# Performance work log

Hardware: AMD Instinct MI355X
Metric: run time of the kernel (lower is better)

Reference implementation:

```python
import jax, jax.numpy as jnp
from jax import lax
import numpy as np

D_MODEL = 2048
BATCH = 4
SEQ = 4096
DEPTH = 1

HEAD_DIM = 128
Q_BLOCK = 128
A_Q_HEADS = 8
A_KV_HEADS = 2
A_REP = A_Q_HEADS // A_KV_HEADS
ROPE_THETA = 10000.0
ROPE_AXIS_DIM = HEAD_DIM // 2
GRID_W = 64
B_WINDOWS = (128, 512, 2048)
B_DILATIONS = (1, 4, 16)
B_GROUPS = 3
B_HEADS_PER_GROUP = 4
B_HEADS = B_GROUPS * B_HEADS_PER_GROUP
B_SIDE = B_WINDOWS[0] // (2 * B_DILATIONS[0])
A_Q_W = A_Q_HEADS * HEAD_DIM
A_KV_W = A_KV_HEADS * HEAD_DIM
B_W = B_HEADS * HEAD_DIM
IN_WIDTHS = (A_Q_W, A_KV_W, A_KV_W, B_W, B_W, B_W, D_MODEL, D_MODEL)
IN_TOTAL = A_Q_W + 2 * A_KV_W + 3 * B_W + 2 * D_MODEL
A_OUT_W = A_Q_W
B_OUT_W = B_HEADS_PER_GROUP * HEAD_DIM
FFN_HIDDEN = -(-8 * D_MODEL // (3 * 256)) * 256
ALPHA = (2.0 * DEPTH) ** 0.25
BETA = (8.0 * DEPTH) ** -0.25
RMS_EPS = 1e-6
LN_EPS = 1e-5


def _layer_norm(x, g, b):
    x32 = x.astype(jnp.float32)
    mu = jnp.mean(x32, axis=-1, keepdims=True)
    var = jnp.mean(jnp.square(x32 - mu), axis=-1, keepdims=True)
    y = (x32 - mu) * lax.rsqrt(var + LN_EPS) * g.astype(jnp.float32) + b.astype(jnp.float32)
    return y.astype(x.dtype)


def _rms_norm(x, g):
    x32 = x.astype(jnp.float32)
    y = x32 * lax.rsqrt(jnp.mean(jnp.square(x32), axis=-1, keepdims=True) + RMS_EPS)
    return (y * g.astype(jnp.float32)).astype(x.dtype)


def _axial_rope_tables(seq_len):
    rows = seq_len // GRID_W
    row_id = jnp.broadcast_to(jnp.arange(rows)[:, None], (rows, GRID_W)).reshape(-1)
    col_id = jnp.broadcast_to(jnp.arange(GRID_W)[None, :], (rows, GRID_W)).reshape(-1)
    n_freq = ROPE_AXIS_DIM // 2
    freqs = ROPE_THETA ** (-jnp.arange(n_freq, dtype=jnp.float32) / n_freq)
    ang_r = row_id.astype(jnp.float32)[:, None] * freqs[None, :]
    ang_c = col_id.astype(jnp.float32)[:, None] * freqs[None, :]
    return (jnp.cos(ang_r), jnp.sin(ang_r), jnp.cos(ang_c), jnp.sin(ang_c))


def _rotate_half(xh, cos, sin):
    x1, x2 = jnp.split(xh, 2, axis=-1)
    c = cos[None, :, None, :]
    s = sin[None, :, None, :]
    return jnp.concatenate([x1 * c - x2 * s, x2 * c + x1 * s], axis=-1)


def _apply_axial_rope(x, tabs):
    cos_r, sin_r, cos_c, sin_c = tabs
    xr = _rotate_half(x[..., :ROPE_AXIS_DIM], cos_r, sin_r)
    xc = _rotate_half(x[..., ROPE_AXIS_DIM:], cos_c, sin_c)
    return jnp.concatenate([xr, xc], axis=-1).astype(x.dtype)


def _gqa_blocks(q, k, v):
    bsz, seq_len = q.shape[0], q.shape[1]
    nb = seq_len // Q_BLOCK
    qb = q.reshape(bsz, nb, Q_BLOCK, A_KV_HEADS, A_REP, HEAD_DIM).swapaxes(0, 1)

    def one_block(qblk):
        s = jnp.einsum('bqgrd,bkgd->bgrqk', qblk, k, preferred_element_type=jnp.float32)
        p = jax.nn.softmax(s, axis=-1)
        return jnp.einsum('bgrqk,bkgd->bqgrd', p.astype(v.dtype), v)

    o = lax.map(one_block, qb)
    return o.swapaxes(0, 1).reshape(bsz, seq_len, A_OUT_W)


def _dilated_offsets():
    side = jnp.arange(-B_SIDE, B_SIDE + 1, dtype=jnp.int32)
    return jnp.stack([dil * side for dil in B_DILATIONS], axis=0)


def _alibi_slopes():
    i = jnp.arange(1, B_HEADS + 1, dtype=jnp.float32)
    return (2.0 ** (-8.0 * i / B_HEADS)).reshape(B_GROUPS, B_HEADS_PER_GROUP)


def _dilated_window_attention(q, k, v):
    bsz, seq_len = q.shape[0], q.shape[1]
    nb = seq_len // Q_BLOCK
    offs = _dilated_offsets()
    bias = -_alibi_slopes()[:, :, None] * jnp.abs(offs).astype(jnp.float32)[:, None, :]
    g_idx = jnp.arange(B_GROUPS)[None, :, None]

    def one_block(n):
        t = n * Q_BLOCK + jnp.arange(Q_BLOCK)
        pos = t[:, None, None] + offs[None, :, :]
        valid = (pos >= 0) & (pos < seq_len)
        pos_c = jnp.clip(pos, 0, seq_len - 1)
        qblk = lax.dynamic_slice_in_dim(q, n * Q_BLOCK, Q_BLOCK, axis=1)
        ks = k[:, pos_c, g_idx]
        vs = v[:, pos_c, g_idx]
        s = jnp.einsum('bqghd,bqgjhd->bqghj', qblk, ks, preferred_element_type=jnp.float32) + bias
        s = jnp.where(valid[None, :, :, None, :], s, -jnp.inf)
        lse = jax.nn.logsumexp(s, axis=-1, keepdims=True)
        p = jnp.exp(s - lse)
        o = jnp.einsum('bqghj,bqgjhd->bqghd', p.astype(v.dtype), vs)
        w = jax.nn.softmax(lse[..., 0], axis=2)
        return jnp.einsum('bqgh,bqghd->bqhd', w.astype(o.dtype), o)

    o = lax.map(one_block, jnp.arange(nb))
    return o.swapaxes(0, 1).reshape(bsz, seq_len, B_OUT_W)


def _hybrid_layer(x, w_in, b_gate, q_norm_a, k_norm_a, w_proj_a, w_proj_b, w_out,
                  ln1_g, ln1_b, w_ffn_gate, w_ffn_up, w_ffn_down, ln2_g, ln2_b, rope_tabs):
    bsz, seq_len, _ = x.shape
    scale = HEAD_DIM ** -0.5
    split_pts = [int(p) for p in np.cumsum(IN_WIDTHS)[:-1]]
    qa, ka, va, qb, kb, vb, ga, gb = jnp.split(x @ w_in, split_pts, axis=-1)
    qa = _apply_axial_rope(_rms_norm(qa.reshape(bsz, seq_len, A_Q_HEADS, HEAD_DIM), q_norm_a), rope_tabs)
    ka = _apply_axial_rope(_rms_norm(ka.reshape(bsz, seq_len, A_KV_HEADS, HEAD_DIM), k_norm_a), rope_tabs)
    va = va.reshape(bsz, seq_len, A_KV_HEADS, HEAD_DIM)
    out_a = _gqa_blocks(qa * scale, ka, va)
    shp = (bsz, seq_len, B_GROUPS, B_HEADS_PER_GROUP, HEAD_DIM)
    out_b = _dilated_window_attention(qb.reshape(shp) * scale, kb.reshape(shp), vb.reshape(shp))
    gate_a = jax.nn.sigmoid(ga + b_gate[0])
    gate_b = jax.nn.sigmoid(gb + b_gate[1])
    mixed = (gate_a * (out_a @ w_proj_a) + gate_b * (out_b @ w_proj_b)) @ w_out
    x = _layer_norm(ALPHA * x + mixed, ln1_g, ln1_b)
    h = jax.nn.silu(x @ w_ffn_gate) * (x @ w_ffn_up)
    x = _layer_norm(ALPHA * x + h @ w_ffn_down, ln2_g, ln2_b)
    return x


def setup_inputs(seed: int = 0) -> dict:
    key = jax.random.key(seed)
    ks = jax.random.split(key, 16)
    f32 = jnp.float32

    def nrm(k, shape, fan_in, s=1.0):
        return jax.random.normal(k, shape, f32) * (s * fan_in ** -0.5)

    col_scale = jnp.concatenate([jnp.full((w,), sc, f32) for w, sc in
                                 zip(IN_WIDTHS, (1.0, 1.0, BETA, 1.0, 1.0, BETA, 1.0, 1.0))])
    return {
        'x': jax.random.normal(ks[0], (BATCH, SEQ, D_MODEL), f32),
        'w_in': nrm(ks[1], (DEPTH, D_MODEL, IN_TOTAL), D_MODEL) * col_scale,
        'b_gate': 0.02 * jax.random.normal(ks[2], (DEPTH, 2, D_MODEL), f32),
        'q_norm_a': 1.0 + 0.02 * jax.random.normal(ks[3], (DEPTH, HEAD_DIM), f32),
        'k_norm_a': 1.0 + 0.02 * jax.random.normal(ks[4], (DEPTH, HEAD_DIM), f32),
        'w_proj_a': nrm(ks[5], (DEPTH, A_OUT_W, D_MODEL), A_OUT_W, BETA),
        'w_proj_b': nrm(ks[6], (DEPTH, B_OUT_W, D_MODEL), B_OUT_W, BETA),
        'w_out': nrm(ks[7], (DEPTH, D_MODEL, D_MODEL), D_MODEL, BETA),
        'ln1_g': 1.0 + 0.02 * jax.random.normal(ks[8], (DEPTH, D_MODEL), f32),
        'ln1_b': 0.02 * jax.random.normal(ks[9], (DEPTH, D_MODEL), f32),
        'w_ffn_gate': nrm(ks[10], (DEPTH, D_MODEL, FFN_HIDDEN), D_MODEL),
        'w_ffn_up': nrm(ks[11], (DEPTH, D_MODEL, FFN_HIDDEN), D_MODEL),
        'w_ffn_down': nrm(ks[12], (DEPTH, FFN_HIDDEN, D_MODEL), FFN_HIDDEN, BETA),
        'ln2_g': 1.0 + 0.02 * jax.random.normal(ks[13], (DEPTH, D_MODEL), f32),
        'ln2_b': 0.02 * jax.random.normal(ks[14], (DEPTH, D_MODEL), f32),
    }


def reference(x, w_in, b_gate, q_norm_a, k_norm_a, w_proj_a, w_proj_b, w_out,
              ln1_g, ln1_b, w_ffn_gate, w_ffn_up, w_ffn_down, ln2_g, ln2_b):
    rope_tabs = _axial_rope_tables(x.shape[1])
    for l in range(DEPTH):
        x = _hybrid_layer(x, w_in[l], b_gate[l], q_norm_a[l], k_norm_a[l], w_proj_a[l], w_proj_b[l],
                          w_out[l], ln1_g[l], ln1_b[l], w_ffn_gate[l], w_ffn_up[l], w_ffn_down[l],
                          ln2_g[l], ln2_b[l], rope_tabs)
    return x
```

## Files before the change

kernel.hip:

```cpp
#include <hip/hip_runtime.h>
#include <hip/hip_bf16.h>
#include <hip/hip_cooperative_groups.h>
#include <cstdio>
#include <cstdint>
#include <cmath>
namespace cg = cooperative_groups;
namespace pg8 {
#define PG8_LAS __attribute__((address_space(3)))
typedef unsigned short bf16_t;
typedef short bf16x8 __attribute__((ext_vector_type(8)));
typedef float f32x4 __attribute__((ext_vector_type(4)));
typedef unsigned u32x4 __attribute__((ext_vector_type(4)));
constexpr int BM = 256, BK = 64, HALF = 128, HTB = HALF * BK * 2  , STAGE_BYTES = 8 * HTB, NXCD = 8, WGM = 8;

__host__ __device__ __forceinline__ int lds_byte(int r, int c) { const int st = (r >> 4) * 2 + (c >> 5), rr = r & 15, cc = c & 31, ob = rr * 64 + cc * 2; return st * 1024 + (ob ^ (((ob >> 9) & 1) << 5)); }
__host__ __device__ __forceinline__ void stage_rc(int b, int& R, int& C) { const int st = b / 1024, sb = b % 1024, swz = sb ^ (((sb >> 9) & 1) << 5); R = (st >> 1) * 16 + swz / 64; C = (st & 1) * 32 + (swz % 64) / 2; }
__host__ __device__ __forceinline__ int perm32(int rho) { const int n = rho >> 4, i = rho & 15; return 8 * (i >> 2) + 4 * n + (i & 3); }

struct Unit { int pm, pn; };
struct Gemm { const bf16_t* A; const bf16_t* Bt; int M, N, K; };

struct StaticOrder {
    int nM, nN, nwg, G, c;
    __host__ __device__ void init(int M, int N, int G_, int c_) { nM = M / BM; nN = N / BM; nwg = nM * nN; G = G_; c = c_; }
    __host__ __device__ bool next(int i, Unit& u) const {
        const long L = (long)i * G + c; if (L >= nwg) return false;
        int wgid = (int)L; { const int q = nwg / NXCD, r = nwg % NXCD, xcd = wgid % NXCD, off = wgid / NXCD; wgid = (xcd < r ? xcd * (q + 1) : r * (q + 1) + (xcd - r) * q) + off; }
        const int nig = WGM * nN, gid = wgid / nig, fm = gid * WGM, gsz = (nM - fm) < WGM ? (nM - fm) : WGM;
        u.pm = fm + ((wgid % nig) % gsz); u.pn = (wgid % nig) / gsz; return true;
    }
    __device__ __forceinline__ void a_ready(const Unit&) const {}
    __device__ __forceinline__ void done(const Unit&) const {}
};

typedef float f32x2_t __attribute__((ext_vector_type(2))); typedef __bf16 bf16x2_t __attribute__((ext_vector_type(2)));
__device__ __forceinline__ unsigned cvt_pk_bf16(float lo, float hi) { f32x2_t v = {lo, hi}; bf16x2_t b = __builtin_convertvector(v, bf16x2_t); return __builtin_bit_cast(unsigned, b); }
typedef float f32x2 __attribute__((ext_vector_type(2)));
typedef unsigned u32x2 __attribute__((ext_vector_type(2)));
__device__ __forceinline__ float sigmoid_f(float x) { return __builtin_amdgcn_rcpf(1.0f + __builtin_amdgcn_exp2f(-1.4426950408889634f * x)); }
__device__ __forceinline__ float bf_lo(unsigned w) { return __uint_as_float(w << 16); }
__device__ __forceinline__ float bf_hi(unsigned w) { return __uint_as_float(w & 0xffff0000u); }

struct EpiQKVG {
    static constexpr bool PERM = true, AFTER_DRAIN = false;
    bf16_t* QKV; bf16_t* G; const float* bgate;
    __device__ __forceinline__ void operator()(const f32x4 (&acc)[2][2][4][2], const Unit& u, int wr, int wc, int fr, int fq) const {
        const int row0 = u.pm * BM + wr * 64 + fr;
        if (u.pn < 24) {
            const int col0 = u.pn * BM + wc * 32 + 8 * fq;
#pragma unroll
            for (int ai = 0; ai < 2; ++ai)
#pragma unroll
                for (int m = 0; m < 4; ++m) { bf16_t* rowp = QKV + (size_t)(row0 + ai * HALF + m * 16) * 6144 + col0;
#pragma unroll
                    for (int bj = 0; bj < 2; ++bj) { const f32x4 v0 = acc[ai][bj][m][0], v1 = acc[ai][bj][m][1];
                        u32x4 w; w.x = cvt_pk_bf16(v0[0], v0[1]); w.y = cvt_pk_bf16(v0[2], v0[3]); w.z = cvt_pk_bf16(v1[0], v1[1]); w.w = cvt_pk_bf16(v1[2], v1[3]);
                        *(u32x4*)(rowp + bj * HALF) = w; } }
        } else {
            const int col0 = (u.pn - 24) * BM + wc * 32 + 8 * fq;
            f32x4 bv[2][2];
#pragma unroll
            for (int bj = 0; bj < 2; ++bj)
#pragma unroll
                for (int n = 0; n < 2; ++n) bv[bj][n] = *(const f32x4*)(bgate + col0 + bj * HALF + 4 * n);
#pragma unroll
            for (int ai = 0; ai < 2; ++ai)
#pragma unroll
                for (int m = 0; m < 4; ++m) { bf16_t* rowp = G + (size_t)(row0 + ai * HALF + m * 16) * 4096 + col0;
#pragma unroll
                    for (int bj = 0; bj < 2; ++bj) { f32x4 v0 = acc[ai][bj][m][0] + bv[bj][0], v1 = acc[ai][bj][m][1] + bv[bj][1];
#pragma unroll
                        for (int e = 0; e < 4; ++e) { v0[e] = sigmoid_f(v0[e]); v1[e] = sigmoid_f(v1[e]); }
                        u32x4 w; w.x = cvt_pk_bf16(v0[0], v0[1]); w.y = cvt_pk_bf16(v0[2], v0[3]); w.z = cvt_pk_bf16(v1[0], v1[1]); w.w = cvt_pk_bf16(v1[2], v1[3]);
                        *(u32x4*)(rowp + bj * HALF) = w; } }
        }
    }
};

struct EpiGateA {
    static constexpr bool PERM = false, AFTER_DRAIN = false;
    float* T; const bf16_t* G;
    __device__ __forceinline__ void operator()(const f32x4 (&acc)[2][2][4][2], const Unit& u, int wr, int wc, int fr, int fq) const {
        const int row0 = u.pm * BM + wr * 64 + fr, col0 = u.pn * BM + wc * 32 + 4 * fq;
#pragma unroll
        for (int ai = 0; ai < 2; ++ai)
#pragma unroll
            for (int m = 0; m < 4; ++m) { const size_t r = (size_t)(row0 + ai * HALF + m * 16);
#pragma unroll
                for (int bj = 0; bj < 2; ++bj)
#pragma unroll
                    for (int n = 0; n < 2; ++n) { const int c = col0 + bj * HALF + n * 16;
                        const u32x2 g = *(const u32x2*)(G + r * 4096 + c); const f32x4 a = acc[ai][bj][m][n];
                        f32x4 o; o[0] = a[0] * bf_lo(g.x); o[1] = a[1] * bf_hi(g.x); o[2] = a[2] * bf_lo(g.y); o[3] = a[3] * bf_hi(g.y);
                        *(f32x4*)(T + r * 2048 + c) = o; }
                if (m & 1) asm volatile("" ::: "memory"); }
    }
};

struct EpiGateB {
    static constexpr bool PERM = true, AFTER_DRAIN = false;
    const float* T; const bf16_t* G; bf16_t* MP;
    __device__ __forceinline__ void operator()(const f32x4 (&acc)[2][2][4][2], const Unit& u, int wr, int wc, int fr, int fq) const {
        const int row0 = u.pm * BM + wr * 64 + fr, col0 = u.pn * BM + wc * 32 + 8 * fq;
// ... 23 lines not shown
        const int row0 = u.pm * BM + wr * 64 + fr, col0 = u.pn * BM + wc * 32 + 4 * fq;
#pragma unroll
        for (int ai = 0; ai < 2; ++ai)
#pragma unroll
            for (int m = 0; m < 4; ++m) { const size_t r = (size_t)(row0 + ai * HALF + m * 16);
#pragma unroll
                for (int bj = 0; bj < 2; ++bj)
#pragma unroll
                    for (int n = 0; n < 2; ++n) { const int c = col0 + bj * HALF + n * 16;
                        const f32x4 b = *(const f32x4*)(base + r * 2048 + c);
                        *(f32x4*)(out + r * 2048 + c) = b * alpha + acc[ai][bj][m][n]; }
                if (m & 1) asm volatile("" ::: "memory"); }
    }
};

struct EpiSwiGLU {
    static constexpr bool PERM = true, AFTER_DRAIN = false;
    bf16_t* H;
    __device__ __forceinline__ void operator()(const f32x4 (&acc)[2][2][4][2], const Unit& u, int wr, int wc, int fr, int fq) const {
        const int row0 = u.pm * BM + wr * 64 + fr, col0 = u.pn * HALF + wc * 32 + 8 * fq;
#pragma unroll
        for (int ai = 0; ai < 2; ++ai)
#pragma unroll
            for (int m = 0; m < 4; ++m) { bf16_t* rowp = H + (size_t)(row0 + ai * HALF + m * 16) * 5632 + col0;
                f32x4 h0, h1;
#pragma unroll
                for (int e = 0; e < 4; ++e) { const float g0 = acc[ai][0][m][0][e], g1 = acc[ai][0][m][1][e];
                    h0[e] = g0 * sigmoid_f(g0) * acc[ai][1][m][0][e]; h1[e] = g1 * sigmoid_f(g1) * acc[ai][1][m][1][e]; }
                u32x4 w; w.x = cvt_pk_bf16(h0[0], h0[1]); w.y = cvt_pk_bf16(h0[2], h0[3]); w.z = cvt_pk_bf16(h1[0], h1[1]); w.w = cvt_pk_bf16(h1[2], h1[3]);
                *(u32x4*)rowp = w; }
    }
};

template <class Epi, class Sched, bool ALIGN_EPI = false, bool SP2 = false>
__device__ __forceinline__ void gemm_phase(PG8_LAS unsigned char* lds, const Gemm g, const Sched& S, const Epi& E, const int tid  ) {
    const int wid = __builtin_amdgcn_readfirstlane(tid >> 6), lane = tid & 63, wr = wid >> 2, wc = wid & 3, fr = lane & 15, fq = lane >> 4;
    const int K = g.K, nt = K / BK;
    unsigned voffA[2], voffB[2];
#pragma unroll
    for (int i = 0; i < 2; ++i) { int R, C; stage_rc(tid * 16 + i * 8192, R, C); const int Rb = Epi::PERM ? ((R & ~31) + perm32(R & 31)) : R;
        voffA[i] = (unsigned)(R * K + C) * 2u; voffB[i] = (unsigned)(Rb * K + C) * 2u; }
    const size_t kstep = (size_t)(BK * 2);
    const size_t hstep = (size_t)HALF * K * 2;
    const size_t tstep = 2 * hstep;
    const unsigned ldsw = (unsigned)wid * 1024u;
    const int aoff = lds_byte(wr * 64 + fr, fq * 8), boff = lds_byte(wc * 32 + fr, fq * 8);
#define PG8_SA(b, h) (((b) * 2 + (h)) * HTB)
#define PG8_SB(b, h) ((4 + (b) * 2 + (h)) * HTB)
#define PG8_STAGE(bufoff, gbase, voff) do { _Pragma("unroll") for (int _i = 0; _i < 2; ++_i) \
        __builtin_amdgcn_global_load_lds((const unsigned*)((const char*)(gbase) + (voff)[_i]), (PG8_LAS unsigned*)(lds + (bufoff) + ldsw + _i * 8192), 16, 0, 0); } while (0)
#define PG8_LDA(dst, b, h) do { _Pragma("unroll") for (int m = 0; m < 4; ++m) _Pragma("unroll") for (int k = 0; k < 2; ++k) dst[m][k] = *(const PG8_LAS bf16x8*)(lds + PG8_SA(b, h) + aoff + m * 2048 + k * 1024); } while (0)
#define PG8_LDB(dst, b, h) do { _Pragma("unroll") for (int n = 0; n < 2; ++n) _Pragma("unroll") for (int k = 0; k < 2; ++k) dst[n][k] = *(const PG8_LAS bf16x8*)(lds + PG8_SB(b, h) + boff + n * 2048 + k * 1024); } while (0)
#define PG8_MMA(ai, bj, At, Bt) do { __builtin_amdgcn_s_setprio(1); _Pragma("unroll") for (int m = 0; m < 4; ++m) _Pragma("unroll") for (int n = 0; n < 2; ++n) _Pragma("unroll") for (int k = 0; k < 2; ++k) \
        acc[ai][bj][m][n] = __builtin_amdgcn_mfma_f32_16x16x32_bf16(Bt[n][k], At[m][k], acc[ai][bj][m][n], 0, 0, 0); __builtin_amdgcn_s_setprio(0); } while (0)
#define PG8_WAIT_V(n) asm volatile("s_waitcnt vmcnt(" #n ")" ::: "memory")
#define PG8_WAIT_L(n) asm volatile("s_waitcnt lgkmcnt(" #n ")" ::: "memory")
#define PG8_BAR __builtin_amdgcn_s_barrier()
#define PG8_SCHED __builtin_amdgcn_sched_barrier(0)
    Unit cur, nxt; int ui = 0;
    if (!S.next(0, cur)) return;
    f32x4 acc[2][2][4][2];
#pragma unroll
    for (int a = 0; a < 2; ++a)
#pragma unroll
        for (int b = 0; b < 2; ++b)
#pragma unroll
            for (int m = 0; m < 4; ++m)
#pragma unroll
                for (int n = 0; n < 2; ++n) acc[a][b][m][n] = (f32x4){0.f, 0.f, 0.f, 0.f};
    bf16x8 At[4][2], B0[2][2], B1[2][2];
    const char* cA = (const char*)g.A + (size_t)cur.pm * tstep; const char* cB = (const char*)g.Bt + (size_t)cur.pn * tstep;
    S.a_ready(cur);
    if constexpr (SP2) {
        PG8_STAGE(PG8_SB(0, 0), cB, voffB); PG8_STAGE(PG8_SB(0, 1), cB + hstep, voffB); PG8_STAGE(PG8_SA(0, 0), cA, voffA); PG8_STAGE(PG8_SA(0, 1), cA + hstep, voffA);
        if (wr == 1) PG8_BAR;
        PG8_WAIT_V(2); PG8_BAR;
        PG8_STAGE(PG8_SB(1, 0), cB + kstep, voffB); PG8_STAGE(PG8_SA(1, 0), cA + kstep, voffA); PG8_STAGE(PG8_SB(1, 1), cB + hstep + kstep, voffB);
        PG8_WAIT_V(6); PG8_BAR;
    } else {
        PG8_STAGE(PG8_SB(0, 0), cB, voffB); PG8_STAGE(PG8_SA(0, 0), cA, voffA); PG8_STAGE(PG8_SB(0, 1), cB + hstep, voffB); PG8_STAGE(PG8_SA(0, 1), cA + hstep, voffA);
        if (wr == 1) PG8_BAR;
        PG8_WAIT_V(4); PG8_BAR;
        PG8_STAGE(PG8_SB(1, 0), cB + kstep, voffB); PG8_STAGE(PG8_SA(1, 0), cA + kstep, voffA); PG8_STAGE(PG8_SB(1, 1), cB + hstep + kstep, voffB);
        PG8_WAIT_V(6); PG8_BAR;
    }
    for (;;) {
        const bool has_next = S.next(ui + 1, nxt);
        const char* nA = has_next ? (const char*)g.A + (size_t)nxt.pm * tstep : cA; const char* nB = has_next ? (const char*)g.Bt + (size_t)nxt.pn * tstep : cB;
        for (int t = 0; t < nt; t += 2) {
            const bool last = (t == nt - 2);
            const char* a1 = cA + (size_t)(t + 1) * kstep;
            const char* a2 = last ? nA : cA + (size_t)(t + 2) * kstep; const char* b2 = last ? nB : cB + (size_t)(t + 2) * kstep;
            const char* a3 = a2 + kstep; const char* b3 = b2 + kstep;
            if (last && has_next) S.a_ready(nxt);
            if constexpr (SP2) {
            PG8_LDB(B0, 0, 0); PG8_LDB(B1, 0, 1); PG8_SCHED; PG8_LDA(At, 0, 0); PG8_STAGE(PG8_SA(1, 1), a1 + hstep, voffA);
            PG8_WAIT_V(8); PG8_WAIT_L(0); PG8_BAR; PG8_MMA(0, 0, At, B0); PG8_MMA(0, 1, At, B1); PG8_BAR; PG8_SCHED;
            PG8_LDA(At, 0, 1); PG8_STAGE(PG8_SB(0, 0), b2, voffB); PG8_STAGE(PG8_SB(0, 1), b2 + hstep, voffB); PG8_STAGE(PG8_SA(0, 0), a2, voffA);
            PG8_WAIT_V(8); PG8_WAIT_L(0); PG8_BAR; PG8_MMA(1, 0, At, B0); PG8_MMA(1, 1, At, B1); PG8_BAR; PG8_SCHED;
            PG8_LDB(B0, 1, 0); PG8_LDB(B1, 1, 1); PG8_SCHED; PG8_LDA(At, 1, 0); PG8_STAGE(PG8_SA(0, 1), a2 + hstep, voffA);
            PG8_WAIT_V(8); PG8_WAIT_L(0); PG8_BAR; PG8_MMA(0, 0, At, B0); PG8_MMA(0, 1, At, B1); PG8_BAR; PG8_SCHED;
            PG8_LDA(At, 1, 1); PG8_STAGE(PG8_SB(1, 0), b3, voffB); PG8_STAGE(PG8_SB(1, 1), b3 + hstep, voffB); PG8_STAGE(PG8_SA(1, 0), a3, voffA);
            PG8_WAIT_V(8); PG8_WAIT_L(0); PG8_BAR; PG8_MMA(1, 0, At, B0); PG8_MMA(1, 1, At, B1); PG8_BAR; PG8_SCHED;
            } else {
            PG8_LDB(B0, 0, 0); PG8_SCHED; PG8_LDA(At, 0, 0); PG8_STAGE(PG8_SA(1, 1), a1 + hstep, voffA);
            PG8_WAIT_L(8); PG8_BAR; PG8_WAIT_L(0); PG8_MMA(0, 0, At, B0); PG8_BAR; PG8_SCHED;
            PG8_LDB(B1, 0, 1); PG8_STAGE(PG8_SB(0, 0), b2, voffB);
            PG8_BAR; PG8_WAIT_L(0); PG8_MMA(0, 1, At, B1); PG8_BAR;
            PG8_LDA(At, 0, 1); PG8_STAGE(PG8_SA(0, 0), a2, voffA);
            PG8_BAR; PG8_WAIT_L(0); PG8_MMA(1, 0, At, B0); PG8_BAR; PG8_SCHED;
            PG8_STAGE(PG8_SB(0, 1), b2 + hstep, voffB);
            PG8_WAIT_V(6); PG8_BAR; PG8_MMA(1, 1, At, B1); PG8_BAR;
            PG8_LDB(B0, 1, 0); PG8_SCHED; PG8_LDA(At, 1, 0); PG8_STAGE(PG8_SA(0, 1), a2 + hstep, voffA);
            PG8_WAIT_L(8); PG8_BAR; PG8_WAIT_L(0); PG8_MMA(0, 0, At, B0); PG8_BAR; PG8_SCHED;
            PG8_LDB(B1, 1, 1); PG8_STAGE(PG8_SB(1, 0), b3, voffB);
            PG8_BAR; PG8_WAIT_L(0); PG8_MMA(0, 1, At, B1); PG8_BAR;
            PG8_LDA(At, 1, 1); PG8_STAGE(PG8_SA(1, 0), a3, voffA);
            PG8_BAR; PG8_WAIT_L(0); PG8_MMA(1, 0, At, B0); PG8_BAR; PG8_SCHED;
            PG8_STAGE(PG8_SB(1, 1), b3 + hstep, voffB);
            PG8_WAIT_V(6); PG8_BAR; PG8_MMA(1, 1, At, B1); PG8_BAR;
            }
        }
        if constexpr (ALIGN_EPI) { if (wr == 0) PG8_BAR; }
        if constexpr (!Epi::AFTER_DRAIN) { E(acc, cur, wr, wc, fr, fq); S.done(cur); }
        if (!has_next) break;
#pragma unroll
        for (int a = 0; a < 2; ++a)
#pragma unroll
            for (int b = 0; b < 2; ++b)
#pragma unroll
                for (int m = 0; m < 4; ++m)
#pragma unroll
                    for (int n = 0; n < 2; ++n) acc[a][b][m][n] = (f32x4){0.f, 0.f, 0.f, 0.f};
        cur = nxt; cA = nA; cB = nB; ++ui;
        if constexpr (ALIGN_EPI) { if (wr == 1) PG8_BAR; }
    }
    PG8_WAIT_V(0);
    if constexpr (!ALIGN_EPI) { if (wr == 0) PG8_BAR; }
    PG8_BAR;
    if constexpr (Epi::AFTER_DRAIN) { E.fused(acc, cur, wr, wc, fr, fq, lds, wid, lane); S.done(cur); }
#undef PG8_SA
#undef PG8_SB
#undef PG8_STAGE
#undef PG8_LDA
#undef PG8_LDB
#undef PG8_MMA
#undef PG8_WAIT_V
#undef PG8_WAIT_L
#undef PG8_BAR
#undef PG8_SCHED
}
}

#ifndef PG8_SP2
#define PG8_SP2 true
// ... 198 lines not shown
        unsigned* bar = b.bar;
        __builtin_amdgcn_s_waitcnt(0);
        unsigned nloc = b.st[0], nx = b.st[1];
        if (nloc == 0u) { xcd_barrier_complete(bar, b.x, nloc, nx); b.st[0] = nloc; b.st[1] = nx; }
        const unsigned old = xb_add(&bar[XB_XSUB(b.x)], 1u);
        const unsigned gen = old / nloc;
        if (old + 1u == (gen + 1u) * nloc) {
            __builtin_amdgcn_fence(__ATOMIC_RELEASE, "agent");
            asm volatile("s_waitcnt vmcnt(0)" ::: "memory");
            const unsigned og = xb_add(&bar[XB_TOP], 1u);
            const unsigned tg = og / nx;
            if (og + 1u == (tg + 1u) * nx) xb_add(&bar[XB_TOPGEN], 1u);
            else XB_SPIN(xb_ld(&bar[XB_TOPGEN]) == tg, bar);
            __builtin_amdgcn_fence(__ATOMIC_ACQUIRE, "agent");
            xb_add(&bar[XB_XGEN(b.x)], 1u);
            asm volatile("s_waitcnt vmcnt(0)" ::: "memory");
        } else {
            XB_SPIN(xb_ld(&bar[XB_XGEN(b.x)]) == gen, bar);
            __builtin_amdgcn_fence(__ATOMIC_ACQUIRE, "agent");
            asm volatile("s_waitcnt vmcnt(0)" ::: "memory");
        }
    }
    __syncthreads();
}

typedef unsigned short bf16u;
typedef unsigned v4u __attribute__((ext_vector_type(4)));
typedef unsigned v2u __attribute__((ext_vector_type(2)));
typedef float f32x4 __attribute__((ext_vector_type(4)));

constexpr int M = 16384, DM = 2048, SEQ = 4096, NIN = 10240, NQKV = 6144, NGATE = 4096, FF = 5632;
constexpr float ALPHA = 1.189207115002721f;
constexpr float RMS_EPS = 1e-6f, LN_EPS = 1e-5f;
constexpr int NTHR = 512, NWAVES = 8;
constexpr int LDS_BYTES = 131072 + 2048;

constexpr size_t MiB = 1u << 20;
constexpr size_t WS_WGU = 1 * MiB, WS_WDN = 45 * MiB, WS_WOUT = 67 * MiB, WS_WPA = 75 * MiB, WS_WPB = 79 * MiB;
constexpr size_t WS_WIN = 81 * MiB, WS_XB = 121 * MiB, WS_QKV = 185 * MiB, WS_G = 377 * MiB, WS_END = 505 * MiB;
constexpr size_t WS_OA = 81 * MiB, WS_OBP = 113 * MiB, WS_LSE = 161 * MiB, WS_OB = 162 * MiB;
constexpr size_t WS_MP = 185 * MiB, WS_X1B = 249 * MiB, WS_H = 313 * MiB;

struct Params {
    const float *x, *w_in, *b_gate, *qn, *kn, *wpa, *wpb, *wout, *ln1g, *ln1b, *wg, *wu, *wd, *ln2g, *ln2b;
    float* out; unsigned char* ws;
};

__device__ __forceinline__ unsigned f2bf(float f) { unsigned u = __builtin_bit_cast(unsigned, f); return (u + 0x7fffu + ((u >> 16) & 1u)) >> 16; }
__device__ __forceinline__ unsigned pk2(float lo, float hi) { return f2bf(lo) | (f2bf(hi) << 16); }
__device__ __forceinline__ float bf2f(unsigned short h) { return __uint_as_float((unsigned)h << 16); }
__device__ __forceinline__ float wave_sum(float v) {
#pragma unroll
    for (int o = 1; o < 64; o <<= 1) v += __shfl_xor(v, o);
    return v;
}

__device__ __forceinline__ void transpose_item(const float* W, int K, int N, bf16u* WT, int k0, int n0, int drow0, LAS float* scr, int lane) {
#pragma unroll 8
    for (int i = 0; i < 32; ++i) { const int kk = 2 * i + (lane >> 5); scr[kk * 33 + (lane & 31)] = W[(size_t)(k0 + kk) * N + n0 + (lane & 31)]; }
    asm volatile("s_waitcnt lgkmcnt(0)" ::: "memory");
    const int c = lane & 7;
#pragma unroll
    for (int j = 0; j < 4; ++j) { const int n = (lane >> 3) + 8 * j; const LAS float* s = scr + (8 * c) * 33 + n;
        v4u o; o.x = pk2(s[0 * 33], s[1 * 33]); o.y = pk2(s[2 * 33], s[3 * 33]); o.z = pk2(s[4 * 33], s[5 * 33]); o.w = pk2(s[6 * 33], s[7 * 33]);
        *(v4u*)(WT + (size_t)(drow0 + n) * K + k0 + 8 * c) = o; }
    asm volatile("s_waitcnt lgkmcnt(0)" ::: "memory");
}

__device__ __forceinline__ void ln_row(const float* src, const float* g, const float* b, float* dst, bf16u* dstb, int lane) {
    const f32x4* xr = (const f32x4*)src + lane;
    f32x4 v[8]; float s = 0.f;
#pragma unroll
    for (int j = 0; j < 8; ++j) { v[j] = xr[64 * j]; s += (v[j].x + v[j].y) + (v[j].z + v[j].w); }
    const float mean = wave_sum(s) * (1.f / DM); float s2 = 0.f;
#pragma unroll
    for (int j = 0; j < 8; ++j) { v[j] = v[j] - mean; s2 += (v[j].x * v[j].x + v[j].y * v[j].y) + (v[j].z * v[j].z + v[j].w * v[j].w); }
    const float rstd = 1.f / sqrtf(wave_sum(s2) * (1.f / DM) + LN_EPS);
    f32x4* o4 = (f32x4*)dst + lane;
#pragma unroll
    for (int j = 0; j < 8; ++j) { const f32x4 gg = ((const f32x4*)g)[64 * j + lane], bb = ((const f32x4*)b)[64 * j + lane];
        const f32x4 y = v[j] * rstd * gg + bb; o4[64 * j] = y;
        if (dstb) { v2u w; w.x = pk2(y.x, y.y); w.y = pk2(y.z, y.w); ((v2u*)dstb)[64 * j + lane] = w; } }
}

#ifndef REP_P0
#define REP_P0 1
#endif
#ifndef REP_A
#define REP_A 1
#endif
#ifndef REP_B
#define REP_B 1
#endif
#ifndef REP_SYNC
#define REP_SYNC 0
#endif
#ifndef REP_LN
#define REP_LN 1
#endif
__global__ void __launch_bounds__(NTHR, 2) mega_fwd(Params p) {
    extern __shared__ __attribute__((aligned(16))) unsigned char lds[];
    cg::grid_group grid = cg::this_grid();
    const int wave = __builtin_amdgcn_readfirstlane((int)threadIdx.x >> 6);
#define FRESH_LANE(L) int L; asm volatile("v_mbcnt_lo_u32_b32 %0, -1, 0\n\tv_mbcnt_hi_u32_b32 %0, -1, %0" : "=v"(L))
    const int G = gridDim.x, bx = blockIdx.x;
    const int vcu = (G % 8 == 0) ? (bx % 8) * (G / 8) + bx / 8 : bx;
    const int gw = vcu * NWAVES + wave, NGW = G * NWAVES;
    unsigned char* ws = p.ws;
    bf16u* WGU = (bf16u*)(ws + WS_WGU); bf16u* WDN = (bf16u*)(ws + WS_WDN); bf16u* WOUT = (bf16u*)(ws + WS_WOUT);
    bf16u* WPA = (bf16u*)(ws + WS_WPA); bf16u* WPB = (bf16u*)(ws + WS_WPB); bf16u* WINT = (bf16u*)(ws + WS_WIN);
    bf16u* XB = (bf16u*)(ws + WS_XB); bf16u* QKV = (bf16u*)(ws + WS_QKV); bf16u* GB = (bf16u*)(ws + WS_G);
    bf16u* OA = (bf16u*)(ws + WS_OA); bf16u* OBP = (bf16u*)(ws + WS_OBP); float* LSE = (float*)(ws + WS_LSE); bf16u* OB = (bf16u*)(ws + WS_OB);
    bf16u* MP = (bf16u*)(ws + WS_MP); bf16u* X1B = (bf16u*)(ws + WS_X1B); bf16u* HB = (bf16u*)(ws + WS_H);
    LAS unsigned char* ldsl = (LAS unsigned char*)lds;
    unsigned* barw = (unsigned*)ws;
    volatile LAS unsigned* MISC = (volatile LAS unsigned*)(ldsl + 131072 + 1024);
    { FRESH_LANE(l0); if (wave == 0 && l0 < 2) MISC[l0] = 0u; if (bx == 0) for (int i = wave * 64 + l0; i < XCD_BAR_WORDS; i += NTHR) __hip_atomic_store(barw + i, 0u, __ATOMIC_RELAXED, __HIP_MEMORY_SCOPE_AGENT); }
#define SEAM() do { FRESH_LANE(ls_); xcd_barrier(xbar, wave == 0 && ls_ == 0); } while (0)

    for (int rep_ = 0; rep_ < REP_P0; ++rep_) {
        FRESH_LANE(lane); const int tid = wave * 64 + lane;
        LAS float* scr = (LAS float*)(ldsl + wave * 8704);
        constexpr int I_IN = 32 * 320, I_G = 32 * 176, I_U = I_G, I_D = 88 * 64, I_O = 32 * 64, I_PA = 16 * 64, I_PB = 8 * 64;
        constexpr int NITEMS = I_IN + I_G + I_U + I_D + I_O + I_PA + I_PB;
        for (int it = gw; it < NITEMS; it += NGW) {
            int r = it;
            if (r < I_IN) { const int kb = r / 320, nb = r % 320; transpose_item(p.w_in, 2048, NIN, WINT, 64 * kb, 32 * nb, 32 * nb, scr, lane); continue; } r -= I_IN;
            if (r < I_G) { const int kb = r / 176, nb = r % 176, n0 = 32 * nb; transpose_item(p.wg, 2048, FF, WGU, 64 * kb, n0, 256 * (n0 >> 7) + (n0 & 127), scr, lane); continue; } r -= I_G;
            if (r < I_U) { const int kb = r / 176, nb = r % 176, n0 = 32 * nb; transpose_item(p.wu, 2048, FF, WGU, 64 * kb, n0, 256 * (n0 >> 7) + 128 + (n0 & 127), scr, lane); continue; } r -= I_U;
            if (r < I_D) { const int kb = r / 64, nb = r % 64; transpose_item(p.wd, FF, 2048, WDN, 64 * kb, 32 * nb, 32 * nb, scr, lane); continue; } r -= I_D;
            if (r < I_O) { const int kb = r / 64, nb = r % 64; transpose_item(p.wout, 2048, 2048, WOUT, 64 * kb, 32 * nb, 32 * nb, scr, lane); continue; } r -= I_O;
            if (r < I_PA) { const int kb = r / 64, nb = r % 64; transpose_item(p.wpa, 1024, 2048, WPA, 64 * kb, 32 * nb, 32 * nb, scr, lane); continue; } r -= I_PA;
            { const int kb = r / 64, nb = r % 64; transpose_item(p.wpb, 512, 2048, WPB, 64 * kb, 32 * nb, 32 * nb, scr, lane); }
        }
        const size_t n8 = (size_t)M * DM / 8;
        for (size_t i = (size_t)bx * NTHR + tid; i < n8; i += (size_t)G * NTHR) {
            const f32x4 a = ((const f32x4*)p.x)[2 * i], b = ((const f32x4*)p.x)[2 * i + 1];
            v4u o; o.x = pk2(a.x, a.y); o.y = pk2(a.z, a.w); o.z = pk2(b.x, b.y); o.w = pk2(b.z, b.w);
            ((v4u*)XB)[i] = o;
        }
    }
    grid.sync();
    XcdBarrier xbar; { FRESH_LANE(l1); xbar = xcd_barrier_post(barw, MISC, wave == 0 && l1 == 0); }

    {
        pg8::Gemm g{XB, WINT, M, NIN, DM}; pg8::StaticOrder S; S.init(M, NIN, G, bx);
        pg8::EpiQKVG E{QKV, GB, p.b_gate};
        FRESH_LANE(lane); pg8::gemm_phase<pg8::EpiQKVG, pg8::StaticOrder, true, PG8_SP2>(ldsl, g, S, E, wave * 64 + lane);
    }
    SEAM();

    {
        FRESH_LANE(lane);
        const int i = lane & 31, h2 = lane >> 5;
        const float freq = __builtin_amdgcn_exp2f(-(float)i * (13.287712379549449f / 32.f));
        const float gq0 = p.qn[i], gq1 = p.qn[i + 32], gq2 = p.qn[i + 64], gq3 = p.qn[i + 96];
        const float gk0 = p.kn[i], gk1 = p.kn[i + 32], gk2 = p.kn[i + 64], gk3 = p.kn[i + 96];
        for (int t = gw; t < M; t += NGW) {
            const int pos = t & (SEQ - 1), rid = pos >> 6, cid = pos & 63;
            float ar = (float)rid * freq * 0.15915494309189535f, ac = (float)cid * freq * 0.15915494309189535f;
            ar -= floorf(ar); ac -= floorf(ac);
            const float sr = __builtin_amdgcn_sinf(ar), cr = __builtin_amdgcn_cosf(ar), sc = __builtin_amdgcn_sinf(ac), cc = __builtin_amdgcn_cosf(ac);
#pragma unroll
            for (int it = 0; it < 5; ++it) {
                const int head = 2 * it + h2; bf16u* hp = QKV + (size_t)t * NQKV + head * 128;
                float a = bf2f(hp[i]), b = bf2f(hp[i + 32]), c = bf2f(hp[i + 64]), d = bf2f(hp[i + 96]);
                float ss = (a * a + b * b) + (c * c + d * d);
#pragma unroll
                for (int o = 1; o < 32; o <<= 1) ss += __shfl_xor(ss, o);
                const float rs = 1.f / sqrtf(ss * (1.f / 128.f) + RMS_EPS);
                const bool isq = head < 8;
                a *= rs * (isq ? gq0 : gk0); b *= rs * (isq ? gq1 : gk1); c *= rs * (isq ? gq2 : gk2); d *= rs * (isq ? gq3 : gk3);
                hp[i] = (bf16u)f2bf(a * cr - b * sr); hp[i + 32] = (bf16u)f2bf(b * cr + a * sr);
                hp[i + 64] = (bf16u)f2bf(c * cc - d * sc); hp[i + 96] = (bf16u)f2bf(d * cc + c * sc);
            }
        }
    }
    SEAM();

    {
        FRESH_LANE(lane); const int tid = wave * 64 + lane;
// ... 35 lines not shown
            v4u o;
#pragma unroll
            for (int e = 0; e < 4; ++e) {
                const float lo = w0 * __uint_as_float(a[e] << 16) + w1 * __uint_as_float(b[e] << 16) + w2 * __uint_as_float(c[e] << 16);
                const float hi = w0 * __uint_as_float(a[e] & 0xffff0000u) + w1 * __uint_as_float(b[e] & 0xffff0000u) + w2 * __uint_as_float(c[e] & 0xffff0000u);
                o[e] = pk2(lo, hi); }
            ((v4u*)(OB + (size_t)t * 512))[lane] = o;
        }
        pg8::Gemm g{OA, WPA, M, DM, 1024}; pg8::StaticOrder S; S.init(M, DM, G, bx);
        pg8::EpiGateA E{p.out, GB};
        FRESH_LANE(lane2); pg8::gemm_phase<pg8::EpiGateA, pg8::StaticOrder, true, PG8_SP2>(ldsl, g, S, E, wave * 64 + lane2);
    }
    SEAM();

    {
        pg8::Gemm g{OB, WPB, M, DM, 512}; pg8::StaticOrder S; S.init(M, DM, G, bx);
        pg8::EpiGateB E{p.out, GB, MP};
        FRESH_LANE(lane2); pg8::gemm_phase<pg8::EpiGateB, pg8::StaticOrder, true, PG8_SP2>(ldsl, g, S, E, wave * 64 + lane2);
    }
    SEAM();

    {
        pg8::Gemm g{MP, WOUT, M, DM, DM}; pg8::StaticOrder S; S.init(M, DM, G, bx);
        pg8::EpiResid E{p.x, p.out, ALPHA};
        FRESH_LANE(lane2); pg8::gemm_phase<pg8::EpiResid, pg8::StaticOrder, true, PG8_SP2>(ldsl, g, S, E, wave * 64 + lane2);
    }
    SEAM();

    for (int rep_ = 0; rep_ < REP_SYNC; ++rep_) SEAM();
    for (int rep_ = 1; rep_ < REP_LN; ++rep_) { FRESH_LANE(lane); for (int t = gw; t < M; t += NGW) ln_row(p.out + (size_t)t * DM, p.ln1g, p.ln1b, (float*)(ws + WS_H) + (size_t)t * DM, X1B + (size_t)t * DM, lane); }
    { FRESH_LANE(lane); for (int t = gw; t < M; t += NGW) ln_row(p.out + (size_t)t * DM, p.ln1g, p.ln1b, p.out + (size_t)t * DM, X1B + (size_t)t * DM, lane); }
    SEAM();

    {
        pg8::Gemm g{X1B, WGU, M, 2 * FF, DM}; pg8::StaticOrder S; S.init(M, 2 * FF, G, bx);
        pg8::EpiSwiGLU E{HB};
        FRESH_LANE(lane2); pg8::gemm_phase<pg8::EpiSwiGLU, pg8::StaticOrder, true, PG8_SP2>(ldsl, g, S, E, wave * 64 + lane2);
    }
    SEAM();

    {
        pg8::Gemm g{HB, WDN, M, DM, FF}; pg8::StaticOrder S; S.init(M, DM, G, bx);
        pg8::EpiResid E{p.out, p.out, ALPHA};
        FRESH_LANE(lane2); pg8::gemm_phase<pg8::EpiResid, pg8::StaticOrder, true, PG8_SP2>(ldsl, g, S, E, wave * 64 + lane2);
    }
    SEAM();

    { FRESH_LANE(lane); for (int t = gw; t < M; t += NGW) ln_row(p.out + (size_t)t * DM, p.ln2g, p.ln2b, p.out + (size_t)t * DM, nullptr, lane); }
}

extern "C" void kernel_launch(void* const* d_in, const int* in_sizes, int n_in, void* d_out, int out_size, void* d_ws, size_t ws_size, hipStream_t stream) {
    static int grid = 0;
    if (grid == 0) {
        if (n_in != 15 || in_sizes[0] != M * DM || out_size != M * DM || ws_size < WS_END) {
            fprintf(stderr, "kernel_launch: shape mismatch n_in %d in0 %d out %d ws %zu (need %zu)\n", n_in, n_in > 0 ? in_sizes[0] : -1, out_size, ws_size, (size_t)WS_END); grid = -1; return; }
        int dev = 0, cus = 0, per_cu = 0;
        hipGetDevice(&dev); hipDeviceGetAttribute(&cus, hipDeviceAttributeMultiprocessorCount, dev);
        if (hipFuncSetAttribute((const void*)mega_fwd, hipFuncAttributeMaxDynamicSharedMemorySize, LDS_BYTES) != hipSuccess) { fprintf(stderr, "kernel_launch: hipFuncSetAttribute failed\n"); grid = -1; return; }
        if (hipOccupancyMaxActiveBlocksPerMultiprocessor(&per_cu, (const void*)mega_fwd, NTHR, LDS_BYTES) != hipSuccess || per_cu < 1) { fprintf(stderr, "kernel_launch: occupancy query gave %d\n", per_cu); per_cu = 1; }
        (void)hipGetLastError();
        grid = cus * per_cu;
    }
    if (grid < 0) return;
    Params p{};
    p.x = (const float*)d_in[0]; p.w_in = (const float*)d_in[1]; p.b_gate = (const float*)d_in[2]; p.qn = (const float*)d_in[3]; p.kn = (const float*)d_in[4];
    p.wpa = (const float*)d_in[5]; p.wpb = (const float*)d_in[6]; p.wout = (const float*)d_in[7]; p.ln1g = (const float*)d_in[8]; p.ln1b = (const float*)d_in[9];
    p.wg = (const float*)d_in[10]; p.wu = (const float*)d_in[11]; p.wd = (const float*)d_in[12]; p.ln2g = (const float*)d_in[13]; p.ln2b = (const float*)d_in[14];
// ... 6 lines not shown
```

Before: 2.408 ms.

## Run input projection GEMM in FP8 with scaled weights and FP8 MFMA

Converts the activations and the w_in weights to FP8 (weights pre-scaled by 64) and runs the QKV/gate input projection through v_mfma_f32_16x16x128_f8f6f4, halving the K bytes streamed per tile, and unscales in the epilogue. The aim is to cut the memory traffic and matrix-op count of the largest projection GEMM. It lowers precision of that GEMM, which may hurt accuracy against the reference. It also adds REP macros for repeating phases.

```diff
diff --git a/kernel.hip b/kernel.hip
--- a/kernel.hip
+++ b/kernel.hip
@@ -11,6 +11,8 @@
 typedef short bf16x8 __attribute__((ext_vector_type(8)));
 typedef float f32x4 __attribute__((ext_vector_type(4)));
 typedef unsigned u32x4 __attribute__((ext_vector_type(4)));
+typedef int i32x4 __attribute__((ext_vector_type(4)));
+typedef int i32x8 __attribute__((ext_vector_type(8)));
 constexpr int BM = 256, BK = 64, HALF = 128, HTB = HALF * BK * 2  , STAGE_BYTES = 8 * HTB, NXCD = 8, WGM = 8;
 
 __host__ __device__ __forceinline__ int lds_byte(int r, int c) { const int st = (r >> 4) * 2 + (c >> 5), rr = r & 15, cc = c & 31, ob = rr * 64 + cc * 2; return st * 1024 + (ob ^ (((ob >> 9) & 1) << 5)); }
@@ -43,7 +45,7 @@
 
 struct EpiQKVG {
     static constexpr bool PERM = true, AFTER_DRAIN = false;
-    bf16_t* QKV; bf16_t* G; const float* bgate;
+    bf16_t* QKV; bf16_t* G; const float* bgate; float sc;
     __device__ __forceinline__ void operator()(const f32x4 (&acc)[2][2][4][2], const Unit& u, int wr, int wc, int fr, int fq) const {
         const int row0 = u.pm * BM + wr * 64 + fr;
         if (u.pn < 24) {
@@ -53,7 +55,7 @@
 #pragma unroll
                 for (int m = 0; m < 4; ++m) { bf16_t* rowp = QKV + (size_t)(row0 + ai * HALF + m * 16) * 6144 + col0;
 #pragma unroll
-                    for (int bj = 0; bj < 2; ++bj) { const f32x4 v0 = acc[ai][bj][m][0], v1 = acc[ai][bj][m][1];
+                    for (int bj = 0; bj < 2; ++bj) { const f32x4 v0 = acc[ai][bj][m][0] * sc, v1 = acc[ai][bj][m][1] * sc;
                         u32x4 w; w.x = cvt_pk_bf16(v0[0], v0[1]); w.y = cvt_pk_bf16(v0[2], v0[3]); w.z = cvt_pk_bf16(v1[0], v1[1]); w.w = cvt_pk_bf16(v1[2], v1[3]);
                         *(u32x4*)(rowp + bj * HALF) = w; } }
         } else {
@@ -68,7 +70,7 @@
 #pragma unroll
                 for (int m = 0; m < 4; ++m) { bf16_t* rowp = G + (size_t)(row0 + ai * HALF + m * 16) * 4096 + col0;
 #pragma unroll
-                    for (int bj = 0; bj < 2; ++bj) { f32x4 v0 = acc[ai][bj][m][0] + bv[bj][0], v1 = acc[ai][bj][m][1] + bv[bj][1];
+                    for (int bj = 0; bj < 2; ++bj) { f32x4 v0 = acc[ai][bj][m][0] * sc + bv[bj][0], v1 = acc[ai][bj][m][1] * sc + bv[bj][1];
 #pragma unroll
                         for (int e = 0; e < 4; ++e) { v0[e] = sigmoid_f(v0[e]); v1[e] = sigmoid_f(v1[e]); }
                         u32x4 w; w.x = cvt_pk_bf16(v0[0], v0[1]); w.y = cvt_pk_bf16(v0[2], v0[3]); w.z = cvt_pk_bf16(v1[0], v1[1]); w.w = cvt_pk_bf16(v1[2], v1[3]);
@@ -158,10 +160,10 @@
     }
 };
 
-template <class Epi, class Sched, bool ALIGN_EPI = false, bool SP2 = false>
+template <class Epi, class Sched, bool ALIGN_EPI = false, bool SP2 = false, bool F8 = false>
 __device__ __forceinline__ void gemm_phase(PG8_LAS unsigned char* lds, const Gemm g, const Sched& S, const Epi& E, const int tid  ) {
     const int wid = __builtin_amdgcn_readfirstlane(tid >> 6), lane = tid & 63, wr = wid >> 2, wc = wid & 3, fr = lane & 15, fq = lane >> 4;
-    const int K = g.K, nt = K / BK;
+    const int K = F8 ? g.K / 2 : g.K, nt = K / BK;
     unsigned voffA[2], voffB[2];
 #pragma unroll
     for (int i = 0; i < 2; ++i) { int R, C; stage_rc(tid * 16 + i * 8192, R, C); const int Rb = Epi::PERM ? ((R & ~31) + perm32(R & 31)) : R;
@@ -175,10 +177,13 @@
 #define PG8_SB(b, h) ((4 + (b) * 2 + (h)) * HTB)
 #define PG8_STAGE(bufoff, gbase, voff) do { _Pragma("unroll") for (int _i = 0; _i < 2; ++_i) \
         __builtin_amdgcn_global_load_lds((const unsigned*)((const char*)(gbase) + (voff)[_i]), (PG8_LAS unsigned*)(lds + (bufoff) + ldsw + _i * 8192), 16, 0, 0); } while (0)
-#define PG8_LDA(dst, b, h) do { _Pragma("unroll") for (int m = 0; m < 4; ++m) _Pragma("unroll") for (int k = 0; k < 2; ++k) dst[m][k] = *(const PG8_LAS bf16x8*)(lds + PG8_SA(b, h) + aoff + m * 2048 + k * 1024); } while (0)
-#define PG8_LDB(dst, b, h) do { _Pragma("unroll") for (int n = 0; n < 2; ++n) _Pragma("unroll") for (int k = 0; k < 2; ++k) dst[n][k] = *(const PG8_LAS bf16x8*)(lds + PG8_SB(b, h) + boff + n * 2048 + k * 1024); } while (0)
-#define PG8_MMA(ai, bj, At, Bt) do { __builtin_amdgcn_s_setprio(1); _Pragma("unroll") for (int m = 0; m < 4; ++m) _Pragma("unroll") for (int n = 0; n < 2; ++n) _Pragma("unroll") for (int k = 0; k < 2; ++k) \
-        acc[ai][bj][m][n] = __builtin_amdgcn_mfma_f32_16x16x32_bf16(Bt[n][k], At[m][k], acc[ai][bj][m][n], 0, 0, 0); __builtin_amdgcn_s_setprio(0); } while (0)
+#define PG8_LDA(dst, b, h) do { _Pragma("unroll") for (int m = 0; m < 4; ++m) { if constexpr (F8) { dst##8[m].lo = *(const PG8_LAS i32x4*)(lds + PG8_SA(b, h) + aoff + m * 2048); dst##8[m].hi = *(const PG8_LAS i32x4*)(lds + PG8_SA(b, h) + aoff + m * 2048 + 1024); } \
+        else { _Pragma("unroll") for (int k = 0; k < 2; ++k) dst[m][k] = *(const PG8_LAS bf16x8*)(lds + PG8_SA(b, h) + aoff + m * 2048 + k * 1024); } } } while (0)
+#define PG8_LDB(dst, b, h) do { _Pragma("unroll") for (int n = 0; n < 2; ++n) { if constexpr (F8) { dst##8[n].lo = *(const PG8_LAS i32x4*)(lds + PG8_SB(b, h) + boff + n * 2048); dst##8[n].hi = *(const PG8_LAS i32x4*)(lds + PG8_SB(b, h) + boff + n * 2048 + 1024); } \
+        else { _Pragma("unroll") for (int k = 0; k < 2; ++k) dst[n][k] = *(const PG8_LAS bf16x8*)(lds + PG8_SB(b, h) + boff + n * 2048 + k * 1024); } } } while (0)
+#define PG8_MMA(ai, bj, At, Bt) do { __builtin_amdgcn_s_setprio(1); _Pragma("unroll") for (int m = 0; m < 4; ++m) _Pragma("unroll") for (int n = 0; n < 2; ++n) { \
+        if constexpr (F8) asm volatile("v_mfma_f32_16x16x128_f8f6f4 %0, %1, %2, %0" : "+v"(acc[ai][bj][m][n]) : "v"(Bt##8[n]), "v"(At##8[m]));   \
+        else { _Pragma("unroll") for (int k = 0; k < 2; ++k) acc[ai][bj][m][n] = __builtin_amdgcn_mfma_f32_16x16x32_bf16(Bt[n][k], At[m][k], acc[ai][bj][m][n], 0, 0, 0); } } __builtin_amdgcn_s_setprio(0); } while (0)
 #define PG8_WAIT_V(n) asm volatile("s_waitcnt vmcnt(" #n ")" ::: "memory")
 #define PG8_WAIT_L(n) asm volatile("s_waitcnt lgkmcnt(" #n ")" ::: "memory")
 #define PG8_BAR __builtin_amdgcn_s_barrier()
@@ -195,6 +200,7 @@
 #pragma unroll
                 for (int n = 0; n < 2; ++n) acc[a][b][m][n] = (f32x4){0.f, 0.f, 0.f, 0.f};
     bf16x8 At[4][2], B0[2][2], B1[2][2];
+    i32x8 At8[4], B08[2], B18[2];
     const char* cA = (const char*)g.A + (size_t)cur.pm * tstep; const char* cB = (const char*)g.Bt + (size_t)cur.pn * tstep;
     S.a_ready(cur);
     if constexpr (SP2) {
@@ -247,6 +253,7 @@
             PG8_WAIT_V(6); PG8_BAR; PG8_MMA(1, 1, At, B1); PG8_BAR;
             }
         }
+        if constexpr (F8) asm volatile("s_nop 15\n\ts_nop 15" ::: "memory");
         if constexpr (ALIGN_EPI) { if (wr == 0) PG8_BAR; }
         if constexpr (!Epi::AFTER_DRAIN) { E(acc, cur, wr, wc, fr, fq); S.done(cur); }
         if (!has_next) break;
@@ -511,6 +518,7 @@
 constexpr int M = 16384, DM = 2048, SEQ = 4096, NIN = 10240, NQKV = 6144, NGATE = 4096, FF = 5632;
 constexpr float ALPHA = 1.189207115002721f;
 constexpr float RMS_EPS = 1e-6f, LN_EPS = 1e-5f;
+constexpr float W8_SCALE = 64.f;
 constexpr int NTHR = 512, NWAVES = 8;
 constexpr int LDS_BYTES = 131072 + 2048;
 
@@ -546,6 +554,24 @@
     asm volatile("s_waitcnt lgkmcnt(0)" ::: "memory");
 }
 
+__device__ __forceinline__ unsigned pk4_fp8(float a, float b, float c, float d) {
+    int w = __builtin_amdgcn_cvt_pk_fp8_f32(a, b, 0, false); w = __builtin_amdgcn_cvt_pk_fp8_f32(c, d, w, true); return (unsigned)w; }
+__device__ __forceinline__ void transpose_item8(const float* W, int K, int N, unsigned char* WT, int k0, int n0, int drow0, LAS float* scr, int lane, float scale) {
+#pragma unroll 8
+    for (int i = 0; i < 32; ++i) { const int kk = 2 * i + (lane >> 5); scr[kk * 33 + (lane & 31)] = W[(size_t)(k0 + kk) * N + n0 + (lane & 31)]; }
+    asm volatile("s_waitcnt lgkmcnt(0)" ::: "memory");
+    const int c = lane & 3;
+#pragma unroll
+    for (int j = 0; j < 2; ++j) { const int n = (lane >> 2) + 16 * j; const LAS float* s = scr + (16 * c) * 33 + n;
+        v4u o;
+        o.x = pk4_fp8(s[0 * 33] * scale, s[1 * 33] * scale, s[2 * 33] * scale, s[3 * 33] * scale);
+        o.y = pk4_fp8(s[4 * 33] * scale, s[5 * 33] * scale, s[6 * 33] * scale, s[7 * 33] * scale);
+        o.z = pk4_fp8(s[8 * 33] * scale, s[9 * 33] * scale, s[10 * 33] * scale, s[11 * 33] * scale);
+        o.w = pk4_fp8(s[12 * 33] * scale, s[13 * 33] * scale, s[14 * 33] * scale, s[15 * 33] * scale);
+        *(v4u*)(WT + (size_t)(drow0 + n) * K + k0 + 16 * c) = o; }
+    asm volatile("s_waitcnt lgkmcnt(0)" ::: "memory");
+}
+
 __device__ __forceinline__ void ln_row(const float* src, const float* g, const float* b, float* dst, bf16u* dstb, int lane) {
     const f32x4* xr = (const f32x4*)src + lane;
     f32x4 v[8]; float s = 0.f;
@@ -562,6 +588,12 @@
         if (dstb) { v2u w; w.x = pk2(y.x, y.y); w.y = pk2(y.z, y.w); ((v2u*)dstb)[64 * j + lane] = w; } }
 }
 
+#ifndef REP_P1
+#define REP_P1 1
+#endif
+#ifndef REP_P7
+#define REP_P7 1
+#endif
 #ifndef REP_P0
 #define REP_P0 1
 #endif
@@ -604,7 +636,7 @@
         constexpr int NITEMS = I_IN + I_G + I_U + I_D + I_O + I_PA + I_PB;
         for (int it = gw; it < NITEMS; it += NGW) {
             int r = it;
-            if (r < I_IN) { const int kb = r / 320, nb = r % 320; transpose_item(p.w_in, 2048, NIN, WINT, 64 * kb, 32 * nb, 32 * nb, scr, lane); continue; } r -= I_IN;
+            if (r < I_IN) { const int kb = r / 320, nb = r % 320; transpose_item8(p.w_in, 2048, NIN, (unsigned char*)WINT, 64 * kb, 32 * nb, 32 * nb, scr, lane, W8_SCALE); continue; } r -= I_IN;
             if (r < I_G) { const int kb = r / 176, nb = r % 176, n0 = 32 * nb; transpose_item(p.wg, 2048, FF, WGU, 64 * kb, n0, 256 * (n0 >> 7) + (n0 & 127), scr, lane); continue; } r -= I_G;
             if (r < I_U) { const int kb = r / 176, nb = r % 176, n0 = 32 * nb; transpose_item(p.wu, 2048, FF, WGU, 64 * kb, n0, 256 * (n0 >> 7) + 128 + (n0 & 127), scr, lane); continue; } r -= I_U;
             if (r < I_D) { const int kb = r / 64, nb = r % 64; transpose_item(p.wd, FF, 2048, WDN, 64 * kb, 32 * nb, 32 * nb, scr, lane); continue; } r -= I_D;
@@ -612,20 +644,20 @@
             if (r < I_PA) { const int kb = r / 64, nb = r % 64; transpose_item(p.wpa, 1024, 2048, WPA, 64 * kb, 32 * nb, 32 * nb, scr, lane); continue; } r -= I_PA;
             { const int kb = r / 64, nb = r % 64; transpose_item(p.wpb, 512, 2048, WPB, 64 * kb, 32 * nb, 32 * nb, scr, lane); }
         }
-        const size_t n8 = (size_t)M * DM / 8;
-        for (size_t i = (size_t)bx * NTHR + tid; i < n8; i += (size_t)G * NTHR) {
-            const f32x4 a = ((const f32x4*)p.x)[2 * i], b = ((const f32x4*)p.x)[2 * i + 1];
-            v4u o; o.x = pk2(a.x, a.y); o.y = pk2(a.z, a.w); o.z = pk2(b.x, b.y); o.w = pk2(b.z, b.w);
+        const size_t n16 = (size_t)M * DM / 16;
+        for (size_t i = (size_t)bx * NTHR + tid; i < n16; i += (size_t)G * NTHR) {
+            const f32x4 a = ((const f32x4*)p.x)[4 * i], b = ((const f32x4*)p.x)[4 * i + 1], c = ((const f32x4*)p.x)[4 * i + 2], d = ((const f32x4*)p.x)[4 * i + 3];
+            v4u o; o.x = pk4_fp8(a.x, a.y, a.z, a.w); o.y = pk4_fp8(b.x, b.y, b.z, b.w); o.z = pk4_fp8(c.x, c.y, c.z, c.w); o.w = pk4_fp8(d.x, d.y, d.z, d.w);
             ((v4u*)XB)[i] = o;
         }
     }
     grid.sync();
     XcdBarrier xbar; { FRESH_LANE(l1); xbar = xcd_barrier_post(barw, MISC, wave == 0 && l1 == 0); }
 
-    {
+    for (int rep_ = 0; rep_ < REP_P1; ++rep_) {
         pg8::Gemm g{XB, WINT, M, NIN, DM}; pg8::StaticOrder S; S.init(M, NIN, G, bx);
-        pg8::EpiQKVG E{QKV, GB, p.b_gate};
-        FRESH_LANE(lane); pg8::gemm_phase<pg8::EpiQKVG, pg8::StaticOrder, true, PG8_SP2>(ldsl, g, S, E, wave * 64 + lane);
+        pg8::EpiQKVG E{QKV, GB, p.b_gate, 1.f / W8_SCALE};
+        FRESH_LANE(lane); pg8::gemm_phase<pg8::EpiQKVG, pg8::StaticOrder, true, PG8_SP2, true>(ldsl, g, S, E, wave * 64 + lane);
     }
     SEAM();
 
@@ -727,7 +759,7 @@
     { FRESH_LANE(lane); for (int t = gw; t < M; t += NGW) ln_row(p.out + (size_t)t * DM, p.ln1g, p.ln1b, p.out + (size_t)t * DM, X1B + (size_t)t * DM, lane); }
     SEAM();
 
-    {
+    for (int rep_ = 0; rep_ < REP_P7; ++rep_) {
         pg8::Gemm g{X1B, WGU, M, 2 * FF, DM}; pg8::StaticOrder S; S.init(M, 2 * FF, G, bx);
         pg8::EpiSwiGLU E{HB};
         FRESH_LANE(lane2); pg8::gemm_phase<pg8::EpiSwiGLU, pg8::StaticOrder, true, PG8_SP2>(ldsl, g, S, E, wave * 64 + lane2);
```

Result: faster. 2.161 ms (-10.3%).
